# Optimization experiments

Hardware: AMD Instinct MI355X
Metric: run time of the kernel (lower is better)

Reference implementation:

```python
import math
import jax
import jax.numpy as jnp
from jax import lax

D_MODEL = 1024
BATCH = 16
SEQ = 2048
DEPTH = 2

BRANCH_WIDTH = D_MODEL // 2
N_BRANCHES = 5
EPS = 1e-6

SSD_HEAD_DIM = 64
SSD_HEADS = BRANCH_WIDTH // SSD_HEAD_DIM
SSD_GROUPS = 2
SSD_HPG = SSD_HEADS // SSD_GROUPS
SSD_STATE = 128
SSD_CONV = 5
SSD_CHUNK = 128
SSD_CONV_CH = BRANCH_WIDTH + 2 * SSD_GROUPS * SSD_STATE

DIFF_HEADS = 4
DIFF_V_DIM = BRANCH_WIDTH // DIFF_HEADS
DIFF_QK_DIM = DIFF_V_DIM // 2
Q_BLOCK = 128

WIN_HEAD_DIM = 64
WIN_Q_HEADS = BRANCH_WIDTH // WIN_HEAD_DIM
WIN_KV_HEADS = 2
WIN_GROUP = WIN_Q_HEADS // WIN_KV_HEADS
WINDOW = 128
WIN_BLOCK = 128

S5_GROUP_CH = 16
S5_GROUPS = BRANCH_WIDTH // S5_GROUP_CH
S5_STATE = 64
S5_DT_MIN = 1e-3
S5_DT_MAX = 1e-1

MEM_LEN = 256
MEM_HEADS = 4
MEM_HEAD_DIM = BRANCH_WIDTH // MEM_HEADS

REL_BUCKETS = 32
REL_MAX_DIST = 128
REL_HEADS = DIFF_HEADS + WIN_Q_HEADS

IN_SIZES = (SSD_CONV_CH, BRANCH_WIDTH, 2 * SSD_HEADS,
            2 * DIFF_HEADS * DIFF_QK_DIM, 2 * DIFF_HEADS * DIFF_QK_DIM, DIFF_HEADS * DIFF_V_DIM, BRANCH_WIDTH,
            WIN_Q_HEADS * WIN_HEAD_DIM, WIN_KV_HEADS * WIN_HEAD_DIM, WIN_KV_HEADS * WIN_HEAD_DIM, BRANCH_WIDTH,
            BRANCH_WIDTH, BRANCH_WIDTH,
            MEM_HEADS * MEM_HEAD_DIM, BRANCH_WIDTH)
IN_WIDTH = sum(IN_SIZES)


def _split_points():
    pts, acc = [], 0
    for size in IN_SIZES[:-1]:
        acc += size
        pts.append(acc)
    return pts


def _rmsnorm(x, g):
    xf = x.astype(jnp.float32)
    y = xf * lax.rsqrt(jnp.mean(xf * xf, axis=-1, keepdims=True) + EPS)
    return (y * g.astype(jnp.float32)).astype(x.dtype)


def _t5_bucket(rel):
    half = REL_BUCKETS // 2
    max_exact = half // 2
    n = jnp.abs(rel)
    nf = jnp.maximum(n, 1).astype(jnp.float32)
    large = max_exact + (jnp.log(nf / max_exact) / math.log(REL_MAX_DIST / max_exact)
                         * (half - max_exact)).astype(jnp.int32)
    large = jnp.minimum(large, half - 1)
    return jnp.where(rel > 0, half, 0) + jnp.where(n < max_exact, n, large)


def _segsum(a):
    t = a.shape[-1]
    cs = jnp.cumsum(a, axis=-1)
    seg = cs[..., :, None] - cs[..., None, :]
    return jnp.where(jnp.tril(jnp.ones((t, t), dtype=bool)), seg, -jnp.inf)


def _depthwise_conv(x, w, b):
    k, c = w.shape
    y = lax.conv_general_dilated(x, w[:, None, :].astype(x.dtype), window_strides=(1,),
                                 padding=[(k // 2, k // 2)], dimension_numbers=('NWC', 'WIO', 'NWC'),
                                 feature_group_count=c)
    return y + b.astype(x.dtype)


def _ssd_scan(xs, a, bm, cm):
    b, s, g, r, p = xs.shape
    n = bm.shape[-1]
    l = SSD_CHUNK
    c = s // l
    xs = xs.reshape(b, c, l, g, r, p)
    bm = bm.reshape(b, c, l, g, n)
    cm = cm.reshape(b, c, l, g, n)
    a = a.reshape(b, c, l, g, r).transpose(0, 1, 3, 4, 2)
    a_cs = jnp.cumsum(a, axis=-1)
    decay_in = jnp.exp(_segsum(a))
    cb = jnp.einsum('bclgn,bcsgn->bcgls', cm, bm)
    y_diag = jnp.einsum('bcgls,bcgrls,bcsgrp->bclgrp', cb, decay_in, xs)
    decay_states = jnp.exp(a_cs[..., -1:] - a_cs)
    states = jnp.einsum('bclgn,bcgrl,bclgrp->bcgrpn', bm, decay_states, xs)
    states = jnp.concatenate([jnp.zeros_like(states[:, :1]), states], axis=1)
    a_last = jnp.pad(a_cs[..., -1], ((0, 0), (1, 0), (0, 0), (0, 0)))
    decay_chunk = jnp.exp(_segsum(a_last.transpose(0, 2, 3, 1)))
    states = jnp.einsum('bgrzc,bcgrpn->bzgrpn', decay_chunk, states)[:, :-1]
    y_off = jnp.einsum('bclgn,bcgrpn,bcgrl->bclgrp', cm, states, jnp.exp(a_cs))
    return (y_diag + y_off).reshape(b, s, g, r, p)


def _ssd_branch(xbc, z, dt_raw, conv_w, conv_b, dt_bias, a_log, d_skip, norm_g):
    bsz, s, _ = xbc.shape
    f32 = jnp.float32
    nbc = SSD_GROUPS * SSD_STATE
    xbc = jax.nn.silu(_depthwise_conv(xbc, conv_w, conv_b)).astype(f32)
    xs = xbc[..., :BRANCH_WIDTH].reshape(bsz, s, SSD_GROUPS, SSD_HPG, SSD_HEAD_DIM)
    bm = xbc[..., BRANCH_WIDTH:BRANCH_WIDTH + nbc].reshape(bsz, s, SSD_GROUPS, SSD_STATE)
    cm = xbc[..., BRANCH_WIDTH + nbc:].reshape(bsz, s, SSD_GROUPS, SSD_STATE)
    dt = jax.nn.softplus(dt_raw.astype(f32).reshape(bsz, s, 2, SSD_HEADS) + dt_bias.astype(f32))
    a = -jnp.exp(a_log.astype(f32))
    dt_f = dt[:, :, 0].reshape(bsz, s, SSD_GROUPS, SSD_HPG)
    dt_b = dt[:, :, 1].reshape(bsz, s, SSD_GROUPS, SSD_HPG)
    flip = lambda t: jnp.flip(t, axis=1)
    y_f = _ssd_scan(xs * dt_f[..., None], dt_f * a[0].reshape(SSD_GROUPS, SSD_HPG), bm, cm)
    y_b = flip(_ssd_scan(flip(xs * dt_b[..., None]), flip(dt_b * a[1].reshape(SSD_GROUPS, SSD_HPG)),
                         flip(bm), flip(cm)))
    y = y_f + y_b + d_skip.astype(f32).reshape(SSD_GROUPS, SSD_HPG, 1) * xs
    y = y.reshape(bsz, s, BRANCH_WIDTH)
    return _rmsnorm(y * jax.nn.silu(z.astype(f32)), norm_g).astype(z.dtype)


def _diff_branch(q, k, v, z, lam_params, subln_g, rel_bias, lam_init):
    bsz, s, _ = q.shape
    f32 = jnp.float32
    q = q.reshape(bsz, s, DIFF_HEADS, 2, DIFF_QK_DIM) * (DIFF_QK_DIM ** -0.5)
    k = k.reshape(bsz, s, DIFF_HEADS, 2, DIFF_QK_DIM)
    v = v.reshape(bsz, s, DIFF_HEADS, DIFF_V_DIM)
    lp = lam_params.astype(f32)
    lam = jnp.exp(jnp.sum(lp[0] * lp[1])) - jnp.exp(jnp.sum(lp[2] * lp[3])) + lam_init
    nb = s // Q_BLOCK
    qb = jnp.moveaxis(q.reshape(bsz, nb, Q_BLOCK, DIFF_HEADS, 2, DIFF_QK_DIM), 1, 0)
    k_pos = jnp.arange(s)
    table = rel_bias[:, :DIFF_HEADS].astype(f32)

    def block(args):
        q_blk, i = args
        scores = jnp.einsum('bqhtd,bkhtd->bhtqk', q_blk, k).astype(f32)
        q_pos = i * Q_BLOCK + jnp.arange(Q_BLOCK)
        bias = table[_t5_bucket(k_pos[None, :] - q_pos[:, None])]
        scores = scores + jnp.transpose(bias, (2, 0, 1))[None, :, None]
        p = jax.nn.softmax(scores, axis=-1)
        attn = p[:, :, 0] - lam * p[:, :, 1]
        return jnp.einsum('bhqk,bkhe->bqhe', attn.astype(v.dtype), v)

    o = lax.map(block, (qb, jnp.arange(nb)))
    o = jnp.moveaxis(o, 0, 1).reshape(bsz, s, DIFF_HEADS, DIFF_V_DIM)
    o = _rmsnorm(o, subln_g) * (1.0 - lam_init)
    return o.reshape(bsz, s, BRANCH_WIDTH) * jax.nn.silu(z)


def _window_branch(q, k, v, z, sink, rel_bias):
    bsz, s, _ = q.shape
    f32 = jnp.float32
    nb = s // WIN_BLOCK
    q = q.reshape(bsz, nb, WIN_BLOCK, WIN_KV_HEADS, WIN_GROUP, WIN_HEAD_DIM) * (WIN_HEAD_DIM ** -0.5)

    def band(t):
        t = t.reshape(bsz, s, WIN_KV_HEADS, WIN_HEAD_DIM)
        tp = jnp.pad(t, ((0, 0), (WIN_BLOCK, WIN_BLOCK), (0, 0), (0, 0)))
        tp = tp.reshape(bsz, nb + 2, WIN_BLOCK, WIN_KV_HEADS, WIN_HEAD_DIM)
        return jnp.concatenate([tp[:, :-2], tp[:, 1:-1], tp[:, 2:]], axis=2)

    kb, vb = band(k), band(v)
    scores = jnp.einsum('bnqgrd,bnkgd->bngrqk', q, kb).astype(f32)
    qi = jnp.arange(WIN_BLOCK)[:, None]
    kj = jnp.arange(3 * WIN_BLOCK)[None, :]
    rel = kj - WIN_BLOCK - qi
    bias = rel_bias[:, DIFF_HEADS:].astype(f32)[_t5_bucket(rel)]
    bias = jnp.transpose(bias, (2, 0, 1)).reshape(WIN_KV_HEADS, WIN_GROUP, WIN_BLOCK, 3 * WIN_BLOCK)
    k_glob = jnp.arange(nb)[:, None] * WIN_BLOCK + kj - WIN_BLOCK
    valid = ((jnp.abs(rel) <= WINDOW)[None] & (k_glob >= 0)[:, None, :] & (k_glob < s)[:, None, :])
    scores = jnp.where(valid[None, :, None, None], scores + bias, -jnp.inf)
    sink_l = sink.astype(f32).reshape(WIN_KV_HEADS, WIN_GROUP)[None, None, :, :, None, None]
    m = jnp.maximum(jnp.max(scores, axis=-1, keepdims=True), sink_l)
    p = jnp.exp(scores - m)
    p = p / (jnp.sum(p, axis=-1, keepdims=True) + jnp.exp(sink_l - m))
    o = jnp.einsum('bngrqk,bnkgd->bnqgrd', p.astype(vb.dtype), vb)
    return o.reshape(bsz, s, BRANCH_WIDTH) * jax.nn.silu(z)


def _s5_direction(uf, lr, li, log_dt, b_re, b_im, c_re, c_im, reverse):
    s = uf.shape[1]
    dt = jnp.exp(log_dt)[:, None]
    mag = jnp.exp(lr * dt)
    a_re = mag * jnp.cos(li * dt)
    a_im = mag * jnp.sin(li * dt)
    den = lr * lr + li * li
    f_re = ((a_re - 1.0) * lr + a_im * li) / den
    f_im = (a_im * lr - (a_re - 1.0) * li) / den
    bb_re = f_re[..., None] * b_re - f_im[..., None] * b_im
    bb_im = f_re[..., None] * b_im + f_im[..., None] * b_re
    bu_re = jnp.einsum('bsgc,gpc->bsgp', uf, bb_re)
    bu_im = jnp.einsum('bsgc,gpc->bsgp', uf, bb_im)
    g, p = lr.shape
    a_re_s = jnp.broadcast_to(a_re[None, None], (1, s, g, p))
    a_im_s = jnp.broadcast_to(a_im[None, None], (1, s, g, p))

    def combine(e1, e2):
        a1r, a1i, b1r, b1i = e1
        a2r, a2i, b2r, b2i = e2
        return (a2r * a1r - a2i * a1i, a2r * a1i + a2i * a1r,
                a2r * b1r - a2i * b1i + b2r, a2r * b1i + a2i * b1r + b2i)

    _, _, xr, xi = lax.associative_scan(combine, (a_re_s, a_im_s, bu_re, bu_im), reverse=reverse, axis=1)
    return jnp.einsum('bsgp,gcp->bsgc', xr, c_re) - jnp.einsum('bsgp,gcp->bsgc', xi, c_im)


def _s5_branch(u, z, lam_re, lam_im, log_dt, b_re, b_im, c_re, c_im, d_skip, glu_w, glu_b):
    bsz, s, _ = u.shape
# ... rest of the reference not shown
```

## Files before the change

kernel.hip:

```cpp
#include <hip/hip_runtime.h>
#include <hip/hip_cooperative_groups.h>
#include <cstdio>
namespace cg = cooperative_groups;

#define DI __device__ __forceinline__
typedef unsigned short u16;
typedef __attribute__((ext_vector_type(8))) short bf16x8;
typedef __attribute__((ext_vector_type(4))) short s16x4;
typedef __attribute__((ext_vector_type(16))) float f32x16;
typedef __attribute__((ext_vector_type(4))) float f32x4;
typedef __attribute__((ext_vector_type(2))) float f32x2;
typedef __attribute__((ext_vector_type(4))) unsigned u32x4;
typedef __attribute__((ext_vector_type(2))) unsigned u32x2;
typedef __attribute__((ext_vector_type(2))) __bf16 bf2_t;

constexpr int S_ = 2048, D_ = 1024, NBATCH = 16, BWID = 512, MEML = 256;
constexpr int PW = 7040;
constexpr int P_XBC = 0, P_SZ = 1024, P_DQ = 1536, P_DK = 2048, P_DV = 2560, P_DZ = 3072, P_CQ = 3584, P_CK = 4096,
              P_CV = 4224, P_CZ = 4352, P_UIN = 4864, P_UZ = 5376, P_MQ = 5888, P_MZ = 6400, P_DT = 6912;
constexpr size_t WIN_OFF = 0, WMG_OFF = 7208960, WBR_OFF = 12451840, WOUT_OFF = 15073280, WGLU_OFF = 16121856,
                 WKV_OFF = 16384000, LAYER_W = 17432576;
constexpr int LUTS = 4096;
constexpr int SMEM_BYTES = 75 * 1024;
constexpr float EPS_ = 1e-6f;
// ... 118 lines not shown
      if (og + 1u == (tg + 1u) * nx) xb_add(&bar[XB_TOPGEN], 1u);
      else XB_SPIN(xb_ld(&bar[XB_TOPGEN]) == tg, bar);
      __builtin_amdgcn_fence(__ATOMIC_ACQUIRE, "agent");
      xb_add(&bar[XB_XGEN(b.x)], 1u);
      asm volatile("s_waitcnt vmcnt(0)" ::: "memory");
    } else {
      XB_SPIN(xb_ld(&bar[XB_XGEN(b.x)]) == gen, bar);
      __builtin_amdgcn_fence(__ATOMIC_ACQUIRE, "agent");
      asm volatile("s_waitcnt vmcnt(0)" ::: "memory");
    }
  }
  __syncthreads();
}

template <int BM, int BN>
DI void gemm_acc(const u16* __restrict__ A, int lda, const u16* __restrict__ Bt, int ldb, int K,
                 f32x16 (&acc)[BM / 64][BN / 64], char* smem) {
  constexpr int MI = BM / 64, NJ = BN / 64, NAC = BM / 32, NBC = BN / 32;
  u16* sA = (u16*)smem;
  u16* sB = sA + BM * 72;
  const int tid = otid(), lane = tid & 63, w = tid >> 6, wm = w >> 1, wn = w & 1, r = lane & 31, h = lane >> 5;
  u32x4 ra[NAC], rb[NBC];
  const int crow_ = tid >> 3, ccol = (tid & 7) * 8;
  const u16* Ap = A + (size_t)crow_ * lda + ccol;
  const u16* Bp = Bt + (size_t)crow_ * ldb + ccol;
#pragma unroll
  for (int i = 0; i < NAC; ++i) ra[i] = *(const u32x4*)(Ap + (size_t)(32 * i) * lda);
#pragma unroll
  for (int i = 0; i < NBC; ++i) rb[i] = *(const u32x4*)(Bp + (size_t)(32 * i) * ldb);
  const int nk = K >> 6;
  for (int kt = 0; kt < nk; ++kt) {
    __syncthreads();
#pragma unroll
    for (int i = 0; i < NAC; ++i) *(u32x4*)(sA + (crow_ + 32 * i) * 72 + ccol) = ra[i];
#pragma unroll
    for (int i = 0; i < NBC; ++i) *(u32x4*)(sB + (crow_ + 32 * i) * 72 + ccol) = rb[i];
    __syncthreads();
    if (kt + 1 < nk) {
      const int ko = (kt + 1) * 64;
#pragma unroll
      for (int i = 0; i < NAC; ++i) ra[i] = *(const u32x4*)(Ap + (size_t)(32 * i) * lda + ko);
#pragma unroll
      for (int i = 0; i < NBC; ++i) rb[i] = *(const u32x4*)(Bp + (size_t)(32 * i) * ldb + ko);
    }
#pragma unroll
    for (int ks = 0; ks < 4; ++ks) {
      bf16x8 b[NJ];
#pragma unroll
      for (int j = 0; j < NJ; ++j) b[j] = ldfrag(sB, 72, wn * (BN / 2) + 32 * j + r, ks * 16 + 8 * h);
#pragma unroll
      for (int i = 0; i < MI; ++i) {
        const bf16x8 a = ldfrag(sA, 72, wm * (BM / 2) + 32 * i + r, ks * 16 + 8 * h);
#pragma unroll
        for (int j = 0; j < NJ; ++j) acc[i][j] = MFMA32(a, b[j], acc[i][j]);
      }
    }
  }
}

template <int MI, int NJ>
DI void zero_acc(f32x16 (&acc)[MI][NJ]) {
#pragma unroll
  for (int i = 0; i < MI; ++i)
#pragma unroll
    for (int j = 0; j < NJ; ++j)
#pragma unroll
      for (int e = 0; e < 16; ++e) acc[i][j][e] = 0.f;
}

#define TILE_WALK_BEGIN(MT, NT, SM, SN)                                                   \
  {                                                                                       \
    const int xg_ = bid & 7, loc_ = bid >> 3, nloc_ = nblk >> 3;                          \
    const int nsn_ = ((NT) + (SN) - 1) / (SN), nst_ = (((MT) + (SM) - 1) / (SM)) * nsn_;  \
// ... 4 lines not shown
#define TILE_WALK_END }}

DI int t5_bucket(int rel) {
  int n = rel < 0 ? -rel : rel;
  float nf = (float)(n > 1 ? n : 1);
  int large = 8 + (int)(logf(nf / 8.f) / logf(16.f) * 8.f);
  large = large < 15 ? large : 15;
  return (rel > 0 ? 16 : 0) + (n < 8 ? n : large);
}

DI void prep_job(const float* __restrict__ src, int K, int Nsrc, u16* __restrict__ dst, int Ndst, int mode,
                 const float* __restrict__ scale, char* smem, int bid, int nblk) {
  u16* sT = (u16*)smem;
  const int tid = otid();
  const int ntn = Ndst >> 6, ntk = K >> 6;
  for (int t = bid; t < ntn * ntk; t += nblk) {
    const int n0 = (t / ntk) << 6, k0 = (t % ntk) << 6;
    const int n = n0 + (tid & 63);
    int sc = n;
    if (mode == 1) sc = (n < 1536) ? n : (n < 6912 ? n + 16 : (n < 6928 ? n - 6912 + 1536 : -1));
    __syncthreads();
#pragma unroll 4
    for (int i = 0; i < 16; ++i) {
      const int k = i * 4 + (tid >> 6);
      float v = 0.f;
      if (sc >= 0) v = src[(size_t)(k0 + k) * Nsrc + sc];
      if (scale) v *= scale[k0 + k];
      sT[(tid & 63) * 72 + k] = f2bf(v);
    }
    __syncthreads();
    const int nn = tid >> 2, ks = (tid & 3) * 16;
    u32x4 v0 = *(const u32x4*)(sT + nn * 72 + ks), v1 = *(const u32x4*)(sT + nn * 72 + ks + 8);
    u16* d = dst + (size_t)(n0 + nn) * K + k0 + ks;
    *(u32x4*)d = v0;
    *(u32x4*)(d + 8) = v1;
  }
}

DI void phase_prologue(const Params& p, char* smem, int bid, int nblk) {
  const int tid = otid(), lane = tid & 63, w = tid >> 6;
  for (int i = bid * 256 + tid; i < 12 * 4095; i += nblk * 256) {
    const int hd = i / 4095, idx = i % 4095;
    p.lut[hd * LUTS + idx] = p.in[2][t5_bucket(idx - 2047) * 12 + hd];
  }
  for (int row = bid * 4 + w; row < NBATCH * MEML; row += nblk * 4) {
    const float* src = p.in[1] + (size_t)row * D_;
    float ss = 0.f;
#pragma unroll
// ... 24 lines not shown
  for (int row = bid * 4 + w; row < nrows; row += nblk * 4) {
    const float* src = x + (size_t)row * D_;
    f32x4 v[4];
    float ss = 0.f;
#pragma unroll
    for (int i = 0; i < 4; ++i) {
      v[i] = *(const f32x4*)(src + i * 256 + lane * 4);
      ss += v[i][0] * v[i][0] + v[i][1] * v[i][1] + v[i][2] * v[i][2] + v[i][3] * v[i][3];
    }
    ss = wave_sum(ss);
    const float rs = rsqrtf(ss / (float)D_ + EPS_);
#pragma unroll
    for (int i = 0; i < 4; ++i) {
      f32x4 gg = *(const f32x4*)(g + i * 256 + lane * 4);
      u32x2 o; o.x = pk2(v[i][0] * rs * gg[0], v[i][1] * rs * gg[1]); o.y = pk2(v[i][2] * rs * gg[2], v[i][3] * rs * gg[3]);
      *(u32x2*)(hdst + (size_t)row * D_ + i * 256 + lane * 4) = o;
    }
  }
}

DI void phase_final(float* __restrict__ x, const float* __restrict__ g, int nrows, int bid, int nblk) {
  const int tid_ = otid(), lane = tid_ & 63, w = tid_ >> 6;
  for (int row = bid * 4 + w; row < nrows; row += nblk * 4) {
    float* src = x + (size_t)row * D_;
    f32x4 v[4];
    float ss = 0.f;
#pragma unroll
    for (int i = 0; i < 4; ++i) {
      v[i] = *(const f32x4*)(src + i * 256 + lane * 4);
      ss += v[i][0] * v[i][0] + v[i][1] * v[i][1] + v[i][2] * v[i][2] + v[i][3] * v[i][3];
    }
// ... 2 lines not shown
#pragma unroll
    for (int i = 0; i < 4; ++i) {
      f32x4 gg = *(const f32x4*)(g + i * 256 + lane * 4);
      f32x4 o; o[0] = v[i][0] * rs * gg[0]; o[1] = v[i][1] * rs * gg[1]; o[2] = v[i][2] * rs * gg[2]; o[3] = v[i][3] * rs * gg[3];
      *(f32x4*)(src + i * 256 + lane * 4) = o;
    }
  }
}

DI void phase_kv(const Params& p, char* smem, int bid, int nblk) {
  const int tid_ = otid(), lane = tid_ & 63, w = tid_ >> 6, wm = w >> 1, wn = w & 1, r = lane & 31, h = lane >> 5;
  for (int t = bid; t < 2 * 32 * 8; t += nblk) {
    const int l = t >> 8, tt = t & 255, m0 = (tt >> 3) * 128, n0 = (tt & 7) * 128;
    f32x16 acc[2][2];
    zero_acc<2, 2>(acc);
    gemm_acc<128, 128>(p.memb + (size_t)m0 * D_, D_, p.W + (size_t)l * LAYER_W + WKV_OFF + (size_t)n0 * D_, D_, D_, acc, smem);
    u16* dst = p.KV + (size_t)l * NBATCH * MEML * D_;
#pragma unroll
    for (int i = 0; i < 2; ++i)
#pragma unroll
      for (int e = 0; e < 16; ++e) {
        const int row = m0 + wm * 64 + 32 * i + crow(e, h);
        const float rs = p.memrs[row];
#pragma unroll
        for (int j = 0; j < 2; ++j) dst[(size_t)row * D_ + n0 + wn * 64 + 32 * j + r] = f2bf(acc[i][j][e] * rs);
      }
  }
}

DI void phase_inproj(const Params& p, int l, int Tg, char* smem, int bid, int nblk) {
  const int tid_ = otid(), lane = tid_ & 63, w = tid_ >> 6, wm = w >> 1, wn = w & 1, r = lane & 31, h = lane >> 5;
  const int MT = Tg / 256, NT = PW / 128;
  TILE_WALK_BEGIN(MT, NT, 8, 8)
    const int m0 = mi * 256, n0 = ni * 128;
    f32x16 acc[4][2];
    zero_acc<4, 2>(acc);
    gemm_acc<256, 128>(p.h + (size_t)m0 * D_, D_, p.W + (size_t)l * LAYER_W + WIN_OFF + (size_t)n0 * D_, D_, D_, acc, smem);
#pragma unroll
    for (int i = 0; i < 4; ++i)
#pragma unroll
      for (int e = 0; e < 16; ++e) {
        const int row = m0 + wm * 128 + 32 * i + crow(e, h);
#pragma unroll
        for (int j = 0; j < 2; ++j) p.P[(size_t)row * PW + n0 + wn * 64 + 32 * j + r] = f2bf(acc[i][j][e]);
      }
  TILE_WALK_END
}

DI void phase_glu(const Params& p, int l, int Tg, char* smem, int bid, int nblk) {
  const int tid_ = otid(), lane = tid_ & 63, w = tid_ >> 6, wm = w >> 1, wn = w & 1, r = lane & 31, h = lane >> 5;
  const float* gb = p.in[24] + (size_t)l * BWID;
  const int ntiles = (Tg / 128) * 4;
  for (int t = bid; t < ntiles; t += nblk) {
    const int m0 = (t >> 2) * 128, n0 = (t & 3) * 128;
    f32x16 acc[2][2];
    zero_acc<2, 2>(acc);
    gemm_acc<128, 128>(p.s5f + (size_t)m0 * BWID, BWID, p.W + (size_t)l * LAYER_W + WGLU_OFF + (size_t)n0 * BWID, BWID, BWID, acc, smem);
#pragma unroll
    for (int i = 0; i < 2; ++i)
#pragma unroll
      for (int e = 0; e < 16; ++e) {
        const int row = m0 + wm * 64 + 32 * i + crow(e, h);
#pragma unroll
        for (int j = 0; j < 2; ++j) {
          const int col = n0 + wn * 64 + 32 * j + r;
          const float g = bf2f(p.s5f[(size_t)row * BWID + col]);
          const float z = bf2f(p.P[(size_t)row * PW + P_UZ + col]);
          p.o3[(size_t)row * BWID + col] = f2bf(g * sigmoidf_(acc[i][j][e] + gb[col]) * siluf_(z));
        }
      }
  }
}

DI void phase_merge(const Params& p, int l, int Tg, u16* __restrict__ ydst, char* smem, int bid, int nblk) {
  const int tid_ = otid(), lane = tid_ & 63, w = tid_ >> 6, wm = w >> 1, wn = w & 1, r = lane & 31, h = lane >> 5;
  const int MT = Tg / 128, NT = 8;
  const u16* W = p.W + (size_t)l * LAYER_W;
  TILE_WALK_BEGIN(MT, NT, 16, 4)
    const int m0 = mi * 128, n0 = ni * 128;
    f32x16 yacc[2][2];
    zero_acc<2, 2>(yacc);
    for (int br = 0; br < 5; ++br) {
      const u16* ob = (br == 0) ? p.o0 : (br == 1) ? p.o1 : (br == 2) ? p.o2 : (br == 3) ? p.o3 : p.o4;
      unsigned* sG = (unsigned*)(smem + 40 * 1024) + tid_;
      {
        f32x16 ag[2][2];
        zero_acc<2, 2>(ag);
        gemm_acc<128, 128>(p.h + (size_t)m0 * D_, D_, W + WMG_OFF + (size_t)br * D_ * D_ + (size_t)n0 * D_, D_, D_, ag, smem);
#pragma unroll
        for (int j = 0; j < 2; ++j) {
          const float b = p.in[28][((size_t)l * 5 + br) * D_ + n0 + wn * 64 + 32 * j + r];
#pragma unroll
          for (int i = 0; i < 2; ++i)
#pragma unroll
            for (int e = 0; e < 8; ++e)
              sG[((i * 2 + j) * 8 + e) * 256] = pk2(sigmoidf_(ag[i][j][2 * e] + b), sigmoidf_(ag[i][j][2 * e + 1] + b));
        }
      }
      f32x16 ap[2][2];
      zero_acc<2, 2>(ap);
      gemm_acc<128, 128>(ob + (size_t)m0 * BWID, BWID, W + WBR_OFF + (size_t)br * D_ * BWID + (size_t)n0 * BWID, BWID, BWID, ap, smem);
#pragma unroll
      for (int i = 0; i < 2; ++i)
#pragma unroll
        for (int j = 0; j < 2; ++j)
#pragma unroll
          for (int e = 0; e < 8; ++e) {
            const unsigned gv = sG[((i * 2 + j) * 8 + e) * 256];
            yacc[i][j][2 * e] += bflo(gv) * ap[i][j][2 * e];
            yacc[i][j][2 * e + 1] += bfhi(gv) * ap[i][j][2 * e + 1];
          }
    }
#pragma unroll
    for (int i = 0; i < 2; ++i)
#pragma unroll
      for (int e = 0; e < 16; ++e) {
        const int row = m0 + wm * 64 + 32 * i + crow(e, h);
#pragma unroll
        for (int j = 0; j < 2; ++j) ydst[(size_t)row * D_ + n0 + wn * 64 + 32 * j + r] = f2bf(yacc[i][j][e]);
      }
  TILE_WALK_END
}

DI void phase_out(const Params& p, int l, int Tg, const u16* ysrc, const float* xin,
                  float* xout, char* smem, int bid, int nblk) {
  const int tid_ = otid(), lane = tid_ & 63, w = tid_ >> 6, wm = w >> 1, wn = w & 1, r = lane & 31, h = lane >> 5;
  const int MT = Tg / 256, NT = 8;
  TILE_WALK_BEGIN(MT, NT, 8, 8)
    const int m0 = mi * 256, n0 = ni * 128;
    f32x16 acc[4][2];
    zero_acc<4, 2>(acc);
    gemm_acc<256, 128>(ysrc + (size_t)m0 * D_, D_, p.W + (size_t)l * LAYER_W + WOUT_OFF + (size_t)n0 * D_, D_, D_, acc, smem);
#pragma unroll
    for (int i = 0; i < 4; ++i)
#pragma unroll
      for (int e = 0; e < 16; ++e) {
        const size_t row = m0 + wm * 128 + 32 * i + crow(e, h);
#pragma unroll
        for (int j = 0; j < 2; ++j) {
          const size_t idx = row * D_ + n0 + wn * 64 + 32 * j + r;
          xout[idx] = xin[idx] + acc[i][j][e];
        }
      }
  TILE_WALK_END
}

DI void phase_conv(const Params& p, int l, int Tg, int bid, int nblk) {
// ... 30 lines not shown
                  f32x16 (&o)[DV / 32], float& l_out, u16* sK, u16* sV) {
  constexpr int LDK = DQK + 8, LDV = DV + 16, NKC = DQK / 32, NVC = DV / 32;
  const int tid = otid(), lane = tid & 63, r = lane & 31, h = lane >> 5;
  u32x4 rk[NKC], rv[NVC];
#pragma unroll
  for (int d = 0; d < DV / 32; ++d)
#pragma unroll
    for (int e = 0; e < 16; ++e) o[d][e] = 0.f;
  float m = m_init, lsum = (h == 0) ? l_init : 0.f;
  {
#pragma unroll
    for (int i = 0; i < NKC; ++i) { const int c = tid + 256 * i, row = c / (DQK / 8), col = (c % (DQK / 8)) * 8; rk[i] = *(const u32x4*)(Kg + (size_t)(kt0 * 64 + row) * ldk + col); }
#pragma unroll
    for (int i = 0; i < NVC; ++i) { const int c = tid + 256 * i, row = c / (DV / 8), col = (c % (DV / 8)) * 8; rv[i] = *(const u32x4*)(Vg + (size_t)(kt0 * 64 + row) * ldv + col); }
  }
  for (int kt = kt0; kt < kt1; ++kt) {
    __syncthreads();
#pragma unroll
    for (int i = 0; i < NKC; ++i) { const int c = tid + 256 * i, row = c / (DQK / 8), col = (c % (DQK / 8)) * 8; *(u32x4*)(sK + row * LDK + col) = rk[i]; }
#pragma unroll
    for (int i = 0; i < NVC; ++i) { const int c = tid + 256 * i, row = c / (DV / 8), col = (c % (DV / 8)) * 8; *(u32x4*)(sV + row * LDV + col) = rv[i]; }
    __syncthreads();
    if (kt + 1 < kt1) {
#pragma unroll
      for (int i = 0; i < NKC; ++i) { const int c = tid + 256 * i, row = c / (DQK / 8), col = (c % (DQK / 8)) * 8; rk[i] = *(const u32x4*)(Kg + (size_t)((kt + 1) * 64 + row) * ldk + col); }
#pragma unroll
      for (int i = 0; i < NVC; ++i) { const int c = tid + 256 * i, row = c / (DV / 8), col = (c % (DV / 8)) * 8; rv[i] = *(const u32x4*)(Vg + (size_t)((kt + 1) * 64 + row) * ldv + col); }
    }
    f32x16 s[2];
#pragma unroll
    for (int t = 0; t < 2; ++t) {
#pragma unroll
      for (int e = 0; e < 16; ++e) s[t][e] = 0.f;
#pragma unroll
      for (int ks = 0; ks < DQK / 16; ++ks) {
        bf16x8 a = ldfrag(sK, LDK, 32 * t + r, 16 * ks + 8 * h);
        s[t] = MFMA32(a, qf[ks], s[t]);
      }
    }
    const int kbase = kt * 64;
    if (lut) {
      const bool far_ = (window == 0) && ((kbase - (q_lo + 31) >= 91) || (q_lo - (kbase + 63) >= 91));
      if (far_) {
        const float bconst = lut[kbase - q_lo + 2047];
#pragma unroll
        for (int t = 0; t < 2; ++t)
#pragma unroll
          for (int e = 0; e < 16; ++e) s[t][e] += bconst;
      } else {
#pragma unroll
        for (int t = 0; t < 2; ++t)
#pragma unroll
          for (int e = 0; e < 16; ++e) {
            const int rel = kbase + 32 * t + crow(e, h) - q_pos;
            float v = s[t][e] + lut[rel + 2047];
            if (window > 0 && (rel > window || rel < -window)) v = -INFINITY;
            s[t][e] = v;
          }
      }
    }
    float mx = s[0][0];
#pragma unroll
    for (int t = 0; t < 2; ++t)
#pragma unroll
      for (int e = 0; e < 16; ++e) mx = fmaxf(mx, s[t][e]);
    mx = fmaxf(mx, __shfl_xor(mx, 32, 64));
    const float mn = fmaxf(m, mx);
    const float alpha = __expf(m - mn);
    m = mn;
    float ps = 0.f;
#pragma unroll
    for (int t = 0; t < 2; ++t)
#pragma unroll
      for (int e = 0; e < 16; ++e) { const float pv = __expf(s[t][e] - mn); s[t][e] = pv; ps += pv; }
    lsum = lsum * alpha + ps;
#pragma unroll
    for (int d = 0; d < DV / 32; ++d)
#pragma unroll
      for (int e = 0; e < 16; ++e) o[d][e] *= alpha;
    bf16x8 pf[2][2];
#pragma unroll
    for (int t = 0; t < 2; ++t)
#pragma unroll
      for (int s2 = 0; s2 < 2; ++s2) pf[t][s2] = pack8(s[t], s2);
#pragma unroll
    for (int d = 0; d < DV / 32; ++d)
#pragma unroll
      for (int t = 0; t < 2; ++t)
#pragma unroll
        for (int s2 = 0; s2 < 2; ++s2) {
          bf16x8 a = ldfrag_tr_perm(sV, LDV, 32 * t + 16 * s2, 32 * d, lane);
          o[d] = MFMA32(a, pf[t][s2], o[d]);
        }
  }
  lsum += __shfl_xor(lsum, 32, 64);
  l_out = lsum;
}

template <int DQK>
DI void load_qfrag(bf16x8 (&qf)[DQK / 16], const u16* qrow, float scale, int h) {
#pragma unroll
  for (int ks = 0; ks < DQK / 16; ++ks) {
    u32x4 v = *(const u32x4*)(qrow + 16 * ks + 8 * h);
    qf[ks] = __builtin_bit_cast(bf16x8, scale8(v, scale));
  }
}

DI void attn_lds(char* smem, u16*& sK, u16*& sV, float*& slut) {
  sK = (u16*)smem; sV = sK + 64 * 136; slut = (float*)(sV + 64 * 144);
}

DI void diff_item(const Params& p, int l, int item, char* smem) {
  const int tid = otid(), lane = tid & 63, w = tid >> 6, r = lane & 31, h = lane >> 5;
  const int bl = item >> 6, hd = (item >> 4) & 3, qb = item & 15;
  u16 *sK, *sV; float* slut;
  attn_lds(smem, sK, sV, slut);
  __syncthreads();
  for (int i = tid; i < 4095; i += 256) slut[i] = p.lut[hd * LUTS + i];
  const float lam_init = 0.8f - 0.6f * expf(-0.3f * (float)l);
  const float* lp = p.in[12] + (size_t)l * 4 * 64;
  const float d1 = wave_sum(lp[lane] * lp[64 + lane]), d2 = wave_sum(lp[128 + lane] * lp[192 + lane]);
  const float lam = expf(d1) - expf(d2) + lam_init;
  const int q_lo = qb * 128 + 32 * w, q_pos = q_lo + r;
  const size_t tokq = (size_t)bl * S_ + q_pos;
  const u16* Pb = p.P + (size_t)bl * S_ * PW;
  f32x16 o[4];
  float lt;
  u16* odst = p.o1 + tokq * BWID + hd * 128;
  {
    bf16x8 qf[4];
    load_qfrag<64>(qf, p.P + tokq * PW + P_DQ + (hd * 2 + 0) * 64, 0.125f, h);
    attn_pass<64, 128>(qf, Pb + P_DK + (hd * 2 + 0) * 64, PW, Pb + P_DV + hd * 128, PW, 0, 32, q_pos, q_lo, slut, 0, -INFINITY, 0.f, o, lt, sK, sV);
    const float inv = 1.f / lt;
#pragma unroll
    for (int d = 0; d < 4; ++d)
#pragma unroll
      for (int g4 = 0; g4 < 4; ++g4) {
        u32x2 ov;
        ov.x = pk2(o[d][4 * g4 + 0] * inv, o[d][4 * g4 + 1] * inv);
        ov.y = pk2(o[d][4 * g4 + 2] * inv, o[d][4 * g4 + 3] * inv);
        *(u32x2*)(odst + 32 * d + 8 * g4 + 4 * h) = ov;
      }
  }
  {
    bf16x8 qf[4];
    load_qfrag<64>(qf, p.P + tokq * PW + P_DQ + (hd * 2 + 1) * 64, 0.125f, h);
    attn_pass<64, 128>(qf, Pb + P_DK + (hd * 2 + 1) * 64, PW, Pb + P_DV + hd * 128, PW, 0, 32, q_pos, q_lo, slut, 0, -INFINITY, 0.f, o, lt, sK, sV);
    const float inv = lam / lt;
#pragma unroll
    for (int d = 0; d < 4; ++d)
#pragma unroll
      for (int g4 = 0; g4 < 4; ++g4) {
        const u32x2 pv = *(const u32x2*)(odst + 32 * d + 8 * g4 + 4 * h);
        o[d][4 * g4 + 0] = bflo(pv.x) - o[d][4 * g4 + 0] * inv;
        o[d][4 * g4 + 1] = bfhi(pv.x) - o[d][4 * g4 + 1] * inv;
        o[d][4 * g4 + 2] = bflo(pv.y) - o[d][4 * g4 + 2] * inv;
        o[d][4 * g4 + 3] = bfhi(pv.y) - o[d][4 * g4 + 3] * inv;
      }
  }
  float ss = 0.f;
#pragma unroll
// ... 12 lines not shown
      const float z0 = bflo(zz.x), z1 = bfhi(zz.x), z2 = bflo(zz.y), z3 = bfhi(zz.y);
      u32x2 ov;
      ov.x = pk2(o[d][4 * g4 + 0] * rs * sg[dv + 0] * siluf_(z0), o[d][4 * g4 + 1] * rs * sg[dv + 1] * siluf_(z1));
      ov.y = pk2(o[d][4 * g4 + 2] * rs * sg[dv + 2] * siluf_(z2), o[d][4 * g4 + 3] * rs * sg[dv + 3] * siluf_(z3));
      *(u32x2*)(odst + dv) = ov;
    }
}

DI void win_item(const Params& p, int l, int item, char* smem) {
  const int tid = otid(), lane = tid & 63, w = tid >> 6, r = lane & 31, h = lane >> 5;
  const int bl = item >> 7, qh = (item >> 4) & 7, qb = item & 15;
  const int kvh = qh >> 2;
  u16 *sK, *sV; float* slut;
  attn_lds(smem, sK, sV, slut);
  __syncthreads();
  for (int i = tid; i < 4095; i += 256) slut[i] = p.lut[(4 + qh) * LUTS + i];
  const float sink = p.in[14][l * 8 + qh];
  const int q_lo = qb * 128 + 32 * w, q_pos = q_lo + r;
  const size_t tokq = (size_t)bl * S_ + q_pos;
  const u16* Pb = p.P + (size_t)bl * S_ * PW;
  int kt0 = qb * 2 - 2; if (kt0 < 0) kt0 = 0;
  int kt1 = qb * 2 + 4; if (kt1 > 32) kt1 = 32;
  f32x16 o[2];
  float lt;
  bf16x8 qf[4];
  load_qfrag<64>(qf, p.P + tokq * PW + P_CQ + qh * 64, 0.125f, h);
  attn_pass<64, 64>(qf, Pb + P_CK + kvh * 64, PW, Pb + P_CV + kvh * 64, PW, kt0, kt1, q_pos, q_lo, slut, 128, sink, 1.f, o, lt, sK, sV);
  const float inv = 1.f / lt;
#pragma unroll
  for (int d = 0; d < 2; ++d)
#pragma unroll
    for (int g4 = 0; g4 < 4; ++g4) {
      const int dv = 32 * d + 8 * g4 + 4 * h;
      const u32x2 zz = *(const u32x2*)(p.P + tokq * PW + P_CZ + qh * 64 + dv);
      const float z0 = bflo(zz.x), z1 = bfhi(zz.x), z2 = bflo(zz.y), z3 = bfhi(zz.y);
      u32x2 ov;
      ov.x = pk2(o[d][4 * g4 + 0] * inv * siluf_(z0), o[d][4 * g4 + 1] * inv * siluf_(z1));
      ov.y = pk2(o[d][4 * g4 + 2] * inv * siluf_(z2), o[d][4 * g4 + 3] * inv * siluf_(z3));
      *(u32x2*)(p.o2 + tokq * BWID + qh * 64 + dv) = ov;
    }
}

DI void mem_item(const Params& p, int l, int grp, int item, char* smem) {
  const int tid = otid(), lane = tid & 63, w = tid >> 6, r = lane & 31, h = lane >> 5;
  const int bl = item >> 6, hd = (item >> 4) & 3, qb = item & 15;
  u16 *sK, *sV; float* slut;
  attn_lds(smem, sK, sV, slut);
  const int q_lo = qb * 128 + 32 * w, q_pos = q_lo + r;
  const size_t tokq = (size_t)bl * S_ + q_pos;
  const int bg = grp * p.BG + bl;
  const u16* kv = p.KV + ((size_t)l * NBATCH + bg) * MEML * D_;
  f32x16 o[4];
  float lt;
  bf16x8 qf[8];
  load_qfrag<128>(qf, p.P + tokq * PW + P_MQ + hd * 128, 0.08838834764831845f, h);
  attn_pass<128, 128>(qf, kv + hd * 128, D_, kv + 512 + hd * 128, D_, 0, 4, q_pos, q_lo, nullptr, 0, -INFINITY, 0.f, o, lt, sK, sV);
  const float inv = 1.f / lt;
#pragma unroll
  for (int d = 0; d < 4; ++d)
#pragma unroll
    for (int g4 = 0; g4 < 4; ++g4) {
      const int dv = 32 * d + 8 * g4 + 4 * h;
      const u32x2 zz = *(const u32x2*)(p.P + tokq * PW + P_MZ + hd * 128 + dv);
      const float z0 = bflo(zz.x), z1 = bfhi(zz.x), z2 = bflo(zz.y), z3 = bfhi(zz.y);
      u32x2 ov;
      ov.x = pk2(o[d][4 * g4 + 0] * inv * siluf_(z0), o[d][4 * g4 + 1] * inv * siluf_(z1));
      ov.y = pk2(o[d][4 * g4 + 2] * inv * siluf_(z2), o[d][4 * g4 + 3] * inv * siluf_(z3));
      *(u32x2*)(p.o4 + tokq * BWID + hd * 128 + dv) = ov;
    }
}
// ... 9 lines not shown
  u16* sS = sX2 + 64 * 80;
  float* sW = (float*)(sS + 64 * 136);
  float* sDt = sW + 64;
  const float Aneg = -expf(p.in[9][(l * 2 + dir) * 8 + hd]);
  const float dtb = p.in[8][(l * 2 + dir) * 8 + hd];
  u16* ydst = dir ? p.syb : p.o0;
  const u16* Pb = p.P + (size_t)bl * S_ * PW;
  const u16* xab = p.xa + (size_t)bl * S_ * 1024;
  __syncthreads();
  for (int i = tid; i < 64 * 136 / 2; i += 256) ((unsigned*)sS)[i] = 0u;
  f32x16 accS[2];
#pragma unroll
  for (int i = 0; i < 2; ++i)
#pragma unroll
    for (int e = 0; e < 16; ++e) accS[i][e] = 0.f;
  for (int cc = 0; cc < 32; ++cc) {
    __syncthreads();
    if (tid < 64) {
      const int pp = 64 * cc + tid, tok = dir ? (S_ - 1 - pp) : pp;
      const float x = bf2f(Pb[(size_t)tok * PW + P_DT + dir * 8 + hd]) + dtb;
      const float dt = x > 20.f ? x : log1pf(expf(x));
      float a = dt * Aneg;
#pragma unroll
      for (int o = 1; o < 64; o <<= 1) { const float t = __shfl_up(a, o, 64); if (lane >= o) a += t; }
      sW[tid] = a;
      sDt[tid] = dt;
    }
#pragma unroll
    for (int i = 0; i < 4; ++i) {
      const int c = tid + 256 * i, row = c >> 4, col = (c & 15) * 8;
      const int pp = 64 * cc + row, tok = dir ? (S_ - 1 - pp) : pp;
      *(u32x4*)(sB + row * 136 + col) = *(const u32x4*)(xab + (size_t)tok * 1024 + 512 + gq * 128 + col);
      *(u32x4*)(sC + row * 136 + col) = *(const u32x4*)(xab + (size_t)tok * 1024 + 768 + gq * 128 + col);
    }
    __syncthreads();
    const float wlast = sW[63];
#pragma unroll
    for (int i = 0; i < 2; ++i) {
      const int c = tid + 256 * i, row = c >> 3, col = (c & 7) * 8;
      const int pp = 64 * cc + row, tok = dir ? (S_ - 1 - pp) : pp;
      const u32x4 v = *(const u32x4*)(xab + (size_t)tok * 1024 + hd * 64 + col);
      const float f1 = sDt[row], f2 = f1 * __expf(wlast - sW[row]);
      *(u32x4*)(sX1 + row * 80 + col) = scale8(v, f1);
      *(u32x4*)(sX2 + row * 80 + col) = scale8(v, f2);
    }
    __syncthreads();
    f32x16 ay;
#pragma unroll
    for (int e = 0; e < 16; ++e) ay[e] = 0.f;
#pragma unroll
    for (int ks = 0; ks < 8; ++ks) {
      bf16x8 a = ldfrag(sS, 136, 32 * ph + r, 16 * ks + 8 * h);
      bf16x8 b = ldfrag(sC, 136, 32 * lt + r, 16 * ks + 8 * h);
      ay = MFMA32(a, b, ay);
    }
    const float wl = sW[32 * lt + r];
    {
      const float ewl = __expf(wl);
#pragma unroll
      for (int e = 0; e < 16; ++e) ay[e] *= ewl;
    }
// ... 211 lines not shown
    it -= n_mem;
    if (MX & 16) win_item(p, l, it, smem);
  }
}

__global__ void __launch_bounds__(256, 2) fwd_megakernel(Params p) {
  extern __shared__ __attribute__((aligned(16))) char smem[];
  __shared__ __attribute__((aligned(16))) unsigned s_misc[8];
  cg::grid_group grid = cg::this_grid();
  const int bid = blockIdx.x, nblk = gridDim.x;
  const int BG = p.BG, Tg = BG * S_, ngrp = NBATCH / BG;
  if (threadIdx.x < 8) s_misc[threadIdx.x] = 0u;
  __syncthreads();
  XcdBarrier xb = xcd_barrier_post(p.bar, (volatile LAS unsigned*)s_misc);
  if (PH & 1) phase_prologue(p, smem, bid, nblk);
  grid.sync();
  if (PH & 2) phase_kv(p, smem, bid, nblk);
  for (int grp = 0; grp < ngrp; ++grp) {
    const size_t rowoff = (size_t)grp * Tg * D_;
    for (int l = 0; l < 2; ++l) {
      const float* xin = (l == 0 ? p.in[0] : (const float*)p.out) + rowoff;
      if (PH & 4) phase_norm(xin, p.in[4] + (size_t)l * D_, p.h, Tg, bid, nblk);
      if (DUP & 4) phase_norm(xin, p.in[4] + (size_t)l * D_, p.h, Tg, bid, nblk);
      xcd_barrier(xb);
      if (PH & 8) phase_inproj(p, l, Tg, smem, bid, nblk);
      xcd_barrier(xb);
      if (PH & 16) phase_conv(p, l, Tg, bid, nblk);
      if (DUP & 16) phase_conv(p, l, Tg, bid, nblk);
      xcd_barrier(xb);
      if (PH & 32) phase_mixers(p, l, grp, p.ctr + grp * 2 + l, smem, (volatile int*)&s_misc[4]);
      xcd_barrier(xb);
// ... 63 lines not shown
```

Before: 5.954 ms.

## Tile weights and normalized activations, prefetch SSD chunks, lazy softmax rescale

Weights and the normalized hidden stream are now stored in 64-wide K-tiled blocks, so each GEMM tile load reads contiguous memory instead of striding across full rows. The weight-prep job is software-pipelined, and the SSD chunk loop prefetches the next chunk's B/C/X/dt into registers while the current chunk computes. Attention switches to exp2 with log2e folded into the scales and LUT, and skips the running-max rescale unless the max rises by more than a threshold. It also batches K and V fragment loads ahead of the MFMAs and replaces the cooperative grid sync with the XCD barrier. This adds register pressure, and the lazy rescale slightly changes numerics.

```diff
diff --git a/kernel.hip b/kernel.hip
--- a/kernel.hip
+++ b/kernel.hip
@@ -156,7 +156,7 @@
 }
 
 template <int BM, int BN>
-DI void gemm_acc(const u16* __restrict__ A, int lda, const u16* __restrict__ Bt, int ldb, int K,
+DI void gemm_acc(const u16* __restrict__ A, int lda, int kstrA, const u16* __restrict__ Bt, int ldb, int kstrB, int K,
                  f32x16 (&acc)[BM / 64][BN / 64], char* smem) {
   constexpr int MI = BM / 64, NJ = BN / 64, NAC = BM / 32, NBC = BN / 32;
   u16* sA = (u16*)smem;
@@ -179,11 +179,11 @@
     for (int i = 0; i < NBC; ++i) *(u32x4*)(sB + (crow_ + 32 * i) * 72 + ccol) = rb[i];
     __syncthreads();
     if (kt + 1 < nk) {
-      const int ko = (kt + 1) * 64;
-#pragma unroll
-      for (int i = 0; i < NAC; ++i) ra[i] = *(const u32x4*)(Ap + (size_t)(32 * i) * lda + ko);
-#pragma unroll
-      for (int i = 0; i < NBC; ++i) rb[i] = *(const u32x4*)(Bp + (size_t)(32 * i) * ldb + ko);
+      const size_t koA = (size_t)(kt + 1) * kstrA, koB = (size_t)(kt + 1) * kstrB;
+#pragma unroll
+      for (int i = 0; i < NAC; ++i) ra[i] = *(const u32x4*)(Ap + (size_t)(32 * i) * lda + koA);
+#pragma unroll
+      for (int i = 0; i < NBC; ++i) rb[i] = *(const u32x4*)(Bp + (size_t)(32 * i) * ldb + koB);
     }
 #pragma unroll
     for (int ks = 0; ks < 4; ++ks) {
@@ -199,6 +199,9 @@
     }
   }
 }
+
+DI size_t wtile(int n0, int K) { return (size_t)(n0 >> 7) * (size_t)(K >> 6) * 8192; }
+DI size_t htile(int m0) { return (size_t)(m0 >> 8) * 16 * 16384 + (size_t)(m0 & 255) * 64; }
 
 template <int MI, int NJ>
 DI void zero_acc(f32x16 (&acc)[MI][NJ]) {
@@ -233,24 +236,32 @@
   u16* sT = (u16*)smem;
   const int tid = otid();
   const int ntn = Ndst >> 6, ntk = K >> 6;
-  for (int t = bid; t < ntn * ntk; t += nblk) {
+  float v[16];
+  auto gl = [&](int t) {
     const int n0 = (t / ntk) << 6, k0 = (t % ntk) << 6;
     const int n = n0 + (tid & 63);
     int sc = n;
     if (mode == 1) sc = (n < 1536) ? n : (n < 6912 ? n + 16 : (n < 6928 ? n - 6912 + 1536 : -1));
-    __syncthreads();
-#pragma unroll 4
+#pragma unroll
     for (int i = 0; i < 16; ++i) {
       const int k = i * 4 + (tid >> 6);
-      float v = 0.f;
-      if (sc >= 0) v = src[(size_t)(k0 + k) * Nsrc + sc];
-      if (scale) v *= scale[k0 + k];
-      sT[(tid & 63) * 72 + k] = f2bf(v);
-    }
+      float x = 0.f;
+      if (sc >= 0) x = src[(size_t)(k0 + k) * Nsrc + sc];
+      if (scale) x *= scale[k0 + k];
+      v[i] = x;
+    }
+  };
+  if (bid < ntn * ntk) gl(bid);
+  for (int t = bid; t < ntn * ntk; t += nblk) {
+    const int n0 = (t / ntk) << 6, k0 = (t % ntk) << 6;
+    __syncthreads();
+#pragma unroll
+    for (int i = 0; i < 16; ++i) sT[(tid & 63) * 72 + i * 4 + (tid >> 6)] = f2bf(v[i]);
+    if (t + nblk < ntn * ntk) gl(t + nblk);
     __syncthreads();
     const int nn = tid >> 2, ks = (tid & 3) * 16;
     u32x4 v0 = *(const u32x4*)(sT + nn * 72 + ks), v1 = *(const u32x4*)(sT + nn * 72 + ks + 8);
-    u16* d = dst + (size_t)(n0 + nn) * K + k0 + ks;
+    u16* d = dst + ((size_t)((n0 + nn) >> 7) * (size_t)(K >> 6) + (size_t)(k0 >> 6)) * 8192 + (size_t)((n0 + nn) & 127) * 64 + ks;
     *(u32x4*)d = v0;
     *(u32x4*)(d + 8) = v1;
   }
@@ -305,7 +316,8 @@
     for (int i = 0; i < 4; ++i) {
       f32x4 gg = *(const f32x4*)(g + i * 256 + lane * 4);
       u32x2 o; o.x = pk2(v[i][0] * rs * gg[0], v[i][1] * rs * gg[1]); o.y = pk2(v[i][2] * rs * gg[2], v[i][3] * rs * gg[3]);
-      *(u32x2*)(hdst + (size_t)row * D_ + i * 256 + lane * 4) = o;
+      const int c = i * 256 + lane * 4;
+      *(u32x2*)(hdst + ((size_t)(row >> 8) * 16 + (c >> 6)) * 16384 + (size_t)(row & 255) * 64 + (c & 63)) = o;
     }
   }
 }
@@ -338,7 +350,7 @@
     const int l = t >> 8, tt = t & 255, m0 = (tt >> 3) * 128, n0 = (tt & 7) * 128;
     f32x16 acc[2][2];
     zero_acc<2, 2>(acc);
-    gemm_acc<128, 128>(p.memb + (size_t)m0 * D_, D_, p.W + (size_t)l * LAYER_W + WKV_OFF + (size_t)n0 * D_, D_, D_, acc, smem);
+    gemm_acc<128, 128>(p.memb + (size_t)m0 * D_, D_, 64, p.W + (size_t)l * LAYER_W + WKV_OFF + wtile(n0, D_), 64, 8192, D_, acc, smem);
     u16* dst = p.KV + (size_t)l * NBATCH * MEML * D_;
 #pragma unroll
     for (int i = 0; i < 2; ++i)
@@ -359,7 +371,7 @@
     const int m0 = mi * 256, n0 = ni * 128;
     f32x16 acc[4][2];
     zero_acc<4, 2>(acc);
-    gemm_acc<256, 128>(p.h + (size_t)m0 * D_, D_, p.W + (size_t)l * LAYER_W + WIN_OFF + (size_t)n0 * D_, D_, D_, acc, smem);
+    gemm_acc<256, 128>(p.h + htile(m0), 64, 16384, p.W + (size_t)l * LAYER_W + WIN_OFF + wtile(n0, D_), 64, 8192, D_, acc, smem);
 #pragma unroll
     for (int i = 0; i < 4; ++i)
 #pragma unroll
@@ -379,7 +391,7 @@
     const int m0 = (t >> 2) * 128, n0 = (t & 3) * 128;
     f32x16 acc[2][2];
     zero_acc<2, 2>(acc);
-    gemm_acc<128, 128>(p.s5f + (size_t)m0 * BWID, BWID, p.W + (size_t)l * LAYER_W + WGLU_OFF + (size_t)n0 * BWID, BWID, BWID, acc, smem);
+    gemm_acc<128, 128>(p.s5f + (size_t)m0 * BWID, BWID, 64, p.W + (size_t)l * LAYER_W + WGLU_OFF + wtile(n0, BWID), 64, 8192, BWID, acc, smem);
 #pragma unroll
     for (int i = 0; i < 2; ++i)
 #pragma unroll
@@ -410,7 +422,7 @@
       {
         f32x16 ag[2][2];
         zero_acc<2, 2>(ag);
-        gemm_acc<128, 128>(p.h + (size_t)m0 * D_, D_, W + WMG_OFF + (size_t)br * D_ * D_ + (size_t)n0 * D_, D_, D_, ag, smem);
+        gemm_acc<128, 128>(p.h + htile(m0), 64, 16384, W + WMG_OFF + (size_t)br * D_ * D_ + wtile(n0, D_), 64, 8192, D_, ag, smem);
 #pragma unroll
         for (int j = 0; j < 2; ++j) {
           const float b = p.in[28][((size_t)l * 5 + br) * D_ + n0 + wn * 64 + 32 * j + r];
@@ -423,7 +435,7 @@
       }
       f32x16 ap[2][2];
       zero_acc<2, 2>(ap);
-      gemm_acc<128, 128>(ob + (size_t)m0 * BWID, BWID, W + WBR_OFF + (size_t)br * D_ * BWID + (size_t)n0 * BWID, BWID, BWID, ap, smem);
+      gemm_acc<128, 128>(ob + (size_t)m0 * BWID, BWID, 64, W + WBR_OFF + (size_t)br * D_ * BWID + wtile(n0, BWID), 64, 8192, BWID, ap, smem);
 #pragma unroll
       for (int i = 0; i < 2; ++i)
 #pragma unroll
@@ -454,7 +466,7 @@
     const int m0 = mi * 256, n0 = ni * 128;
     f32x16 acc[4][2];
     zero_acc<4, 2>(acc);
-    gemm_acc<256, 128>(ysrc + (size_t)m0 * D_, D_, p.W + (size_t)l * LAYER_W + WOUT_OFF + (size_t)n0 * D_, D_, D_, acc, smem);
+    gemm_acc<256, 128>(ysrc + (size_t)m0 * D_, D_, 64, p.W + (size_t)l * LAYER_W + WOUT_OFF + wtile(n0, D_), 64, 8192, D_, acc, smem);
 #pragma unroll
     for (int i = 0; i < 4; ++i)
 #pragma unroll
@@ -515,6 +527,7 @@
 #pragma unroll
     for (int i = 0; i < NVC; ++i) { const int c = tid + 256 * i, row = c / (DV / 8), col = (c % (DV / 8)) * 8; rv[i] = *(const u32x4*)(Vg + (size_t)(kt0 * 64 + row) * ldv + col); }
   }
+#pragma unroll 1
   for (int kt = kt0; kt < kt1; ++kt) {
     __syncthreads();
 #pragma unroll
@@ -531,13 +544,13 @@
     f32x16 s[2];
 #pragma unroll
     for (int t = 0; t < 2; ++t) {
+      bf16x8 ka[DQK / 16];
+#pragma unroll
+      for (int ks = 0; ks < DQK / 16; ++ks) ka[ks] = ldfrag(sK, LDK, 32 * t + r, 16 * ks + 8 * h);
 #pragma unroll
       for (int e = 0; e < 16; ++e) s[t][e] = 0.f;
 #pragma unroll
-      for (int ks = 0; ks < DQK / 16; ++ks) {
-        bf16x8 a = ldfrag(sK, LDK, 32 * t + r, 16 * ks + 8 * h);
-        s[t] = MFMA32(a, qf[ks], s[t]);
-      }
+      for (int ks = 0; ks < DQK / 16; ++ks) s[t] = MFMA32(ka[ks], qf[ks], s[t]);
     }
     const int kbase = kt * 64;
     if (lut) {
@@ -566,33 +579,39 @@
 #pragma unroll
       for (int e = 0; e < 16; ++e) mx = fmaxf(mx, s[t][e]);
     mx = fmaxf(mx, __shfl_xor(mx, 32, 64));
-    const float mn = fmaxf(m, mx);
-    const float alpha = __expf(m - mn);
-    m = mn;
+    if (__builtin_amdgcn_ballot_w64(mx > m + 8.f) != 0ull) {
+      const float mn = fmaxf(m, mx);
+      const float alpha = __builtin_amdgcn_exp2f(m - mn);
+      m = mn;
+      lsum *= alpha;
+#pragma unroll
+      for (int d = 0; d < DV / 32; ++d)
+#pragma unroll
+        for (int e = 0; e < 16; ++e) o[d][e] *= alpha;
+    }
     float ps = 0.f;
 #pragma unroll
     for (int t = 0; t < 2; ++t)
 #pragma unroll
-      for (int e = 0; e < 16; ++e) { const float pv = __expf(s[t][e] - mn); s[t][e] = pv; ps += pv; }
-    lsum = lsum * alpha + ps;
-#pragma unroll
-    for (int d = 0; d < DV / 32; ++d)
-#pragma unroll
-      for (int e = 0; e < 16; ++e) o[d][e] *= alpha;
+      for (int e = 0; e < 16; ++e) { const float pv = __builtin_amdgcn_exp2f(s[t][e] - m); s[t][e] = pv; ps += pv; }
+    lsum += ps;
     bf16x8 pf[2][2];
 #pragma unroll
     for (int t = 0; t < 2; ++t)
 #pragma unroll
       for (int s2 = 0; s2 < 2; ++s2) pf[t][s2] = pack8(s[t], s2);
 #pragma unroll
-    for (int d = 0; d < DV / 32; ++d)
+    for (int d = 0; d < DV / 32; ++d) {
+      bf16x8 va[2][2];
 #pragma unroll
       for (int t = 0; t < 2; ++t)
 #pragma unroll
-        for (int s2 = 0; s2 < 2; ++s2) {
-          bf16x8 a = ldfrag_tr_perm(sV, LDV, 32 * t + 16 * s2, 32 * d, lane);
-          o[d] = MFMA32(a, pf[t][s2], o[d]);
-        }
+        for (int s2 = 0; s2 < 2; ++s2) va[t][s2] = ldfrag_tr_perm(sV, LDV, 32 * t + 16 * s2, 32 * d, lane);
+#pragma unroll
+      for (int t = 0; t < 2; ++t)
+#pragma unroll
+        for (int s2 = 0; s2 < 2; ++s2) o[d] = MFMA32(va[t][s2], pf[t][s2], o[d]);
+    }
   }
   lsum += __shfl_xor(lsum, 32, 64);
   l_out = lsum;
@@ -617,7 +636,7 @@
   u16 *sK, *sV; float* slut;
   attn_lds(smem, sK, sV, slut);
   __syncthreads();
-  for (int i = tid; i < 4095; i += 256) slut[i] = p.lut[hd * LUTS + i];
+  for (int i = tid; i < 4095; i += 256) slut[i] = p.lut[hd * LUTS + i] * 1.4426950408889634f;
   const float lam_init = 0.8f - 0.6f * expf(-0.3f * (float)l);
   const float* lp = p.in[12] + (size_t)l * 4 * 64;
   const float d1 = wave_sum(lp[lane] * lp[64 + lane]), d2 = wave_sum(lp[128 + lane] * lp[192 + lane]);
@@ -630,7 +649,7 @@
   u16* odst = p.o1 + tokq * BWID + hd * 128;
   {
     bf16x8 qf[4];
-    load_qfrag<64>(qf, p.P + tokq * PW + P_DQ + (hd * 2 + 0) * 64, 0.125f, h);
+    load_qfrag<64>(qf, p.P + tokq * PW + P_DQ + (hd * 2 + 0) * 64, 0.125f * 1.4426950408889634f, h);
     attn_pass<64, 128>(qf, Pb + P_DK + (hd * 2 + 0) * 64, PW, Pb + P_DV + hd * 128, PW, 0, 32, q_pos, q_lo, slut, 0, -INFINITY, 0.f, o, lt, sK, sV);
     const float inv = 1.f / lt;
 #pragma unroll
@@ -645,7 +664,7 @@
   }
   {
     bf16x8 qf[4];
-    load_qfrag<64>(qf, p.P + tokq * PW + P_DQ + (hd * 2 + 1) * 64, 0.125f, h);
+    load_qfrag<64>(qf, p.P + tokq * PW + P_DQ + (hd * 2 + 1) * 64, 0.125f * 1.4426950408889634f, h);
     attn_pass<64, 128>(qf, Pb + P_DK + (hd * 2 + 1) * 64, PW, Pb + P_DV + hd * 128, PW, 0, 32, q_pos, q_lo, slut, 0, -INFINITY, 0.f, o, lt, sK, sV);
     const float inv = lam / lt;
 #pragma unroll
@@ -688,7 +707,7 @@
   u16 *sK, *sV; float* slut;
   attn_lds(smem, sK, sV, slut);
   __syncthreads();
-  for (int i = tid; i < 4095; i += 256) slut[i] = p.lut[(4 + qh) * LUTS + i];
+  for (int i = tid; i < 4095; i += 256) slut[i] = p.lut[(4 + qh) * LUTS + i] * 1.4426950408889634f;
   const float sink = p.in[14][l * 8 + qh];
   const int q_lo = qb * 128 + 32 * w, q_pos = q_lo + r;
   const size_t tokq = (size_t)bl * S_ + q_pos;
@@ -698,8 +717,8 @@
   f32x16 o[2];
   float lt;
   bf16x8 qf[4];
-  load_qfrag<64>(qf, p.P + tokq * PW + P_CQ + qh * 64, 0.125f, h);
-  attn_pass<64, 64>(qf, Pb + P_CK + kvh * 64, PW, Pb + P_CV + kvh * 64, PW, kt0, kt1, q_pos, q_lo, slut, 128, sink, 1.f, o, lt, sK, sV);
+  load_qfrag<64>(qf, p.P + tokq * PW + P_CQ + qh * 64, 0.125f * 1.4426950408889634f, h);
+  attn_pass<64, 64>(qf, Pb + P_CK + kvh * 64, PW, Pb + P_CV + kvh * 64, PW, kt0, kt1, q_pos, q_lo, slut, 128, sink * 1.4426950408889634f, 1.f, o, lt, sK, sV);
   const float inv = 1.f / lt;
 #pragma unroll
   for (int d = 0; d < 2; ++d)
@@ -727,7 +746,7 @@
   f32x16 o[4];
   float lt;
   bf16x8 qf[8];
-  load_qfrag<128>(qf, p.P + tokq * PW + P_MQ + hd * 128, 0.08838834764831845f, h);
+  load_qfrag<128>(qf, p.P + tokq * PW + P_MQ + hd * 128, 0.08838834764831845f * 1.4426950408889634f, h);
   attn_pass<128, 128>(qf, kv + hd * 128, D_, kv + 512 + hd * 128, D_, 0, 4, q_pos, q_lo, nullptr, 0, -INFINITY, 0.f, o, lt, sK, sV);
   const float inv = 1.f / lt;
 #pragma unroll
@@ -767,11 +786,33 @@
   for (int i = 0; i < 2; ++i)
 #pragma unroll
     for (int e = 0; e < 16; ++e) accS[i][e] = 0.f;
+  u32x4 rB[4], rC[4], rX[2];
+  float rdt = 0.f;
+  auto prefetch = [&](int cc) {
+    if (tid < 64) {
+      const int pp = 64 * cc + tid, tok = dir ? (S_ - 1 - pp) : pp;
+      rdt = bf2f(Pb[(size_t)tok * PW + P_DT + dir * 8 + hd]);
+    }
+#pragma unroll
+    for (int i = 0; i < 4; ++i) {
+      const int c = tid + 256 * i, row = c >> 4, col = (c & 15) * 8;
+      const int pp = 64 * cc + row, tok = dir ? (S_ - 1 - pp) : pp;
+      rB[i] = *(const u32x4*)(xab + (size_t)tok * 1024 + 512 + gq * 128 + col);
+      rC[i] = *(const u32x4*)(xab + (size_t)tok * 1024 + 768 + gq * 128 + col);
+    }
+#pragma unroll
+    for (int i = 0; i < 2; ++i) {
+      const int c = tid + 256 * i, row = c >> 3, col = (c & 7) * 8;
+      const int pp = 64 * cc + row, tok = dir ? (S_ - 1 - pp) : pp;
+      rX[i] = *(const u32x4*)(xab + (size_t)tok * 1024 + hd * 64 + col);
+    }
+  };
+  prefetch(0);
+#pragma unroll 1
   for (int cc = 0; cc < 32; ++cc) {
     __syncthreads();
     if (tid < 64) {
-      const int pp = 64 * cc + tid, tok = dir ? (S_ - 1 - pp) : pp;
-      const float x = bf2f(Pb[(size_t)tok * PW + P_DT + dir * 8 + hd]) + dtb;
+      const float x = rdt + dtb;
       const float dt = x > 20.f ? x : log1pf(expf(x));
       float a = dt * Aneg;
 #pragma unroll
@@ -782,22 +823,20 @@
 #pragma unroll
     for (int i = 0; i < 4; ++i) {
       const int c = tid + 256 * i, row = c >> 4, col = (c & 15) * 8;
-      const int pp = 64 * cc + row, tok = dir ? (S_ - 1 - pp) : pp;
-      *(u32x4*)(sB + row * 136 + col) = *(const u32x4*)(xab + (size_t)tok * 1024 + 512 + gq * 128 + col);
-      *(u32x4*)(sC + row * 136 + col) = *(const u32x4*)(xab + (size_t)tok * 1024 + 768 + gq * 128 + col);
+      *(u32x4*)(sB + row * 136 + col) = rB[i];
+      *(u32x4*)(sC + row * 136 + col) = rC[i];
     }
     __syncthreads();
     const float wlast = sW[63];
 #pragma unroll
     for (int i = 0; i < 2; ++i) {
       const int c = tid + 256 * i, row = c >> 3, col = (c & 7) * 8;
-      const int pp = 64 * cc + row, tok = dir ? (S_ - 1 - pp) : pp;
-      const u32x4 v = *(const u32x4*)(xab + (size_t)tok * 1024 + hd * 64 + col);
       const float f1 = sDt[row], f2 = f1 * __expf(wlast - sW[row]);
-      *(u32x4*)(sX1 + row * 80 + col) = scale8(v, f1);
-      *(u32x4*)(sX2 + row * 80 + col) = scale8(v, f2);
+      *(u32x4*)(sX1 + row * 80 + col) = scale8(rX[i], f1);
+      *(u32x4*)(sX2 + row * 80 + col) = scale8(rX[i], f2);
     }
     __syncthreads();
+    if (cc + 1 < 32) prefetch(cc + 1);
     f32x16 ay;
 #pragma unroll
     for (int e = 0; e < 16; ++e) ay[e] = 0.f;
@@ -1039,7 +1078,8 @@
   __syncthreads();
   XcdBarrier xb = xcd_barrier_post(p.bar, (volatile LAS unsigned*)s_misc);
   if (PH & 1) phase_prologue(p, smem, bid, nblk);
-  grid.sync();
+  if (p.BG < 0) grid.sync();
+  xcd_barrier(xb);
   if (PH & 2) phase_kv(p, smem, bid, nblk);
   for (int grp = 0; grp < ngrp; ++grp) {
     const size_t rowoff = (size_t)grp * Tg * D_;
```

Measured after the change: 5.603 ms. 1.06x faster.
